# Kernel tuning notes

Measured on AMD Instinct MI355X. Metric: run time of the kernel, lower is better.

Reference implementation:

```python
"""Hybrid decoder layer with parallel head groups (Hymba-style integration).

One layer = pre-RMSNorm -> ONE combined input projection whose columns are
partitioned between two head groups that read the same normalised input:
  group A: differential attention (4 heads, two softmax maps per head, learned lambda,
           per-head RMSNorm, full-head rotary theta=10000), SiLU-gated;
  group B: multi-head latent attention (8 heads, low-rank compressed q and kv,
           decoupled shared rotary key), SiLU-gated;
concatenated over head groups -> ONE output projection -> residual add ->
per-layer embedding p[i] projected to D_MODEL, gated by sigmoid of the residual,
added -> final RMSNorm.

Inputs:  x (BATCH, SEQ, D_MODEL) f32, p (DEPTH, BATCH, SEQ, 256) f32,
         positions (BATCH, SEQ) int32, plus per-layer weights stacked over DEPTH.
Output:  (BATCH, SEQ, D_MODEL).
"""
import math
import jax, jax.numpy as jnp
from jax import lax
import numpy as np

D_MODEL = 1024
BATCH = 8
SEQ = 4096
DEPTH = 1

PLE_DIM = 256
ROPE_THETA = 10000.0
RMS_EPS = 1e-6
Q_BLOCK = 128

D_MIX = D_MODEL
DIFF_WIDTH = D_MIX // 2
DIFF_HEADS = 4
DIFF_HD = DIFF_WIDTH // (2 * DIFF_HEADS)
MLA_WIDTH = D_MIX - DIFF_WIDTH
MLA_HEADS = 8
MLA_NOPE = 64
MLA_ROPE = 32
MLA_V = MLA_WIDTH // MLA_HEADS
MLA_Q_LORA = 384
MLA_KV_LORA = 128
SPLIT_SIZES = (DIFF_WIDTH, DIFF_WIDTH, DIFF_WIDTH, DIFF_WIDTH,
               MLA_Q_LORA, MLA_KV_LORA, MLA_ROPE, MLA_WIDTH)
D_IN = sum(SPLIT_SIZES)


def rms_norm(x, g):
    xf = x.astype(jnp.float32)
    y = xf * lax.rsqrt(jnp.mean(xf * xf, axis=-1, keepdims=True) + RMS_EPS)
    return (y * g.astype(jnp.float32)).astype(x.dtype)


def rope(x, pos):
    d = x.shape[-1]
    inv = ROPE_THETA ** (-jnp.arange(0, d, 2, dtype=jnp.float32) / d)
    ang = pos.astype(jnp.float32)[..., None] * inv
    cos = jnp.cos(ang)[:, :, None, :]
    sin = jnp.sin(ang)[:, :, None, :]
    xf = x.astype(jnp.float32)
    x1, x2 = xf[..., : d // 2], xf[..., d // 2:]
    return jnp.concatenate([x1 * cos - x2 * sin, x2 * cos + x1 * sin], axis=-1).astype(x.dtype)


def to_blocks(t):
    b, s = t.shape[:2]
    return t.reshape(b, s // Q_BLOCK, Q_BLOCK, *t.shape[2:]).swapaxes(0, 1)


def from_blocks(t):
    nb, b, blk = t.shape[:3]
    return t.swapaxes(0, 1).reshape(b, nb * blk, *t.shape[3:])


def causal_probs(scores, start, seq):
    q_idx = start + jnp.arange(Q_BLOCK)
    k_idx = jnp.arange(seq)
    mask = k_idx[None, :] <= q_idx[:, None]
    return jax.nn.softmax(jnp.where(mask, scores, -jnp.inf), axis=-1)


def diff_attention(q, k, v, lam, pos):
    b, s, h, _, d = q.shape
    q = rope(q.reshape(b, s, 2 * h, d), pos).reshape(b, s, h, 2, d)
    k = rope(k.reshape(b, s, 2 * h, d), pos).reshape(b, s, h, 2, d)
    scale = d ** -0.5

    def block(args):
        qb, start = args
        sc = jnp.einsum('bqhmd,bkhmd->mbhqk', qb, k).astype(jnp.float32) * scale
        pr = causal_probs(sc, start, s)
        a = pr[0] - lam * pr[1]
        return jnp.einsum('bhqk,bkhe->bqhe', a.astype(v.dtype), v)

    starts = jnp.arange(s // Q_BLOCK) * Q_BLOCK
    return from_blocks(lax.map(block, (to_blocks(q), starts)))


def mla_attention(q_nope, q_rope, k_nope, k_rope, v):
    s = q_nope.shape[1]
    scale = (MLA_NOPE + MLA_ROPE) ** -0.5

    def block(args):
        qn, qr, start = args
        sc = (jnp.einsum('bqhd,bkhd->bhqk', qn, k_nope)
              + jnp.einsum('bqhr,bkr->bhqk', qr, k_rope)).astype(jnp.float32) * scale
        pr = causal_probs(sc, start, s)
        return jnp.einsum('bhqk,bkhd->bqhd', pr.astype(v.dtype), v)

    starts = jnp.arange(s // Q_BLOCK) * Q_BLOCK
    return from_blocks(lax.map(block, (to_blocks(q_nope), to_blocks(q_rope), starts)))


def setup_inputs(seed: int = 0) -> dict:
    key = jax.random.key(seed)
    ks = jax.random.split(key, 16)
    nrm = jax.random.normal
    f32 = jnp.float32
    x = nrm(ks[0], (BATCH, SEQ, D_MODEL), f32)
    p = nrm(ks[1], (DEPTH, BATCH, SEQ, PLE_DIM), f32)
    offset = jax.random.randint(ks[2], (BATCH, 1), 0, 1024, dtype=jnp.int32)
    positions = (offset + jnp.arange(SEQ, dtype=jnp.int32)[None, :]).astype(jnp.int32)
    norm_g = 1.0 + 0.02 * nrm(ks[3], (DEPTH, D_MODEL), f32)
    w_in = nrm(ks[4], (DEPTH, D_MODEL, D_IN), f32) * D_MODEL ** -0.5
    diff_lambda = 0.1 * nrm(ks[5], (DEPTH, 4, DIFF_HD), f32)
    diff_subln_g = 1.0 + 0.02 * nrm(ks[6], (DEPTH, 2 * DIFF_HD), f32)
    mla_q_norm_g = 1.0 + 0.02 * nrm(ks[7], (DEPTH, MLA_Q_LORA), f32)
    w_uq = nrm(ks[8], (DEPTH, MLA_Q_LORA, MLA_HEADS * (MLA_NOPE + MLA_ROPE)), f32) * MLA_Q_LORA ** -0.5
    mla_kv_norm_g = 1.0 + 0.02 * nrm(ks[9], (DEPTH, MLA_KV_LORA), f32)
    w_ukv = nrm(ks[10], (DEPTH, MLA_KV_LORA, MLA_HEADS * (MLA_NOPE + MLA_V)), f32) * MLA_KV_LORA ** -0.5
    w_out = nrm(ks[11], (DEPTH, D_MIX, D_MODEL), f32) * D_MIX ** -0.5
    w_ple = nrm(ks[12], (DEPTH, PLE_DIM, D_MODEL), f32) * PLE_DIM ** -0.5
    w_ple_gate = nrm(ks[13], (DEPTH, D_MODEL, D_MODEL), f32) * D_MODEL ** -0.5
    final_norm_g = 1.0 + 0.02 * nrm(ks[14], (D_MODEL,), f32)
    return {"x": x, "p": p, "positions": positions, "norm_g": norm_g, "w_in": w_in,
            "diff_lambda": diff_lambda, "diff_subln_g": diff_subln_g,
            "mla_q_norm_g": mla_q_norm_g, "w_uq": w_uq, "mla_kv_norm_g": mla_kv_norm_g,
            "w_ukv": w_ukv, "w_out": w_out, "w_ple": w_ple, "w_ple_gate": w_ple_gate,
            "final_norm_g": final_norm_g}


def reference(x, p, positions, norm_g, w_in, diff_lambda, diff_subln_g, mla_q_norm_g, w_uq,
              mla_kv_norm_g, w_ukv, w_out, w_ple, w_ple_gate, final_norm_g):
    b, s, _ = x.shape
    offsets = [int(o) for o in np.cumsum(SPLIT_SIZES)[:-1]]
    h = x
    for i in range(DEPTH):
        n = rms_norm(h, norm_g[i])
        proj = n @ w_in[i]
        dq, dk, dv, dgate, cq, ckv, kr, mgate = jnp.split(proj, offsets, axis=-1)

        lq1, lk1, lq2, lk2 = diff_lambda[i].astype(jnp.float32)
        lam_init = 0.8 - 0.6 * math.exp(-0.3 * i)
        lam = jnp.exp(jnp.sum(lq1 * lk1)) - jnp.exp(jnp.sum(lq2 * lk2)) + lam_init
        od = diff_attention(dq.reshape(b, s, DIFF_HEADS, 2, DIFF_HD),
                            dk.reshape(b, s, DIFF_HEADS, 2, DIFF_HD),
                            dv.reshape(b, s, DIFF_HEADS, 2 * DIFF_HD), lam, positions)
        od = rms_norm(od, diff_subln_g[i]) * (1.0 - lam_init)
        od = od.reshape(b, s, DIFF_WIDTH) * jax.nn.silu(dgate)

        q = (rms_norm(cq, mla_q_norm_g[i]) @ w_uq[i]).reshape(b, s, MLA_HEADS, MLA_NOPE + MLA_ROPE)
        q_nope = q[..., :MLA_NOPE]
        q_rope = rope(q[..., MLA_NOPE:], positions)
        kv = (rms_norm(ckv, mla_kv_norm_g[i]) @ w_ukv[i]).reshape(b, s, MLA_HEADS, MLA_NOPE + MLA_V)
        k_nope, v = kv[..., :MLA_NOPE], kv[..., MLA_NOPE:]
        k_rope = rope(kr[:, :, None, :], positions)[:, :, 0, :]
        om = mla_attention(q_nope, q_rope, k_nope, k_rope, v).reshape(b, s, MLA_WIDTH)
        om = om * jax.nn.silu(mgate)

        h = h + jnp.concatenate([od, om], axis=-1) @ w_out[i]

        h = h + (p[i] @ w_ple[i]) * jax.nn.sigmoid(h @ w_ple_gate[i])
    return rms_norm(h, final_norm_g)
```

## Files before the change

### kernel.hip

```cpp
#include <hip/hip_runtime.h>
#include <hip/hip_cooperative_groups.h>
#include <cstdio>
#include <cstdint>

namespace cg = cooperative_groups;
typedef unsigned short bf16_t;

constexpr int BATCH = 8, SEQ = 4096, T = BATCH * SEQ, DM = 1024, DIN = 3104, PLE_DIM = 256;
constexpr int OFF_DQ = 0, OFF_DK = 512, OFF_DV = 1024, OFF_DG = 1536, OFF_CQ = 2048, OFF_CKV = 2432, OFF_KR = 2560, OFF_MG = 2592;
constexpr int QLORA = 384, KVLORA = 128, CQP = 512;
constexpr float RMS_EPS = 1e-6f;
constexpr float LOG2E = 1.4426950408889634f;
constexpr float C2D = 0.125f * LOG2E;
constexpr float C2M = 0.10206207261596575f * LOG2E;
constexpr float LAM_INIT = 0.2f;
constexpr int NT = 512;

constexpr size_t MiB = 1u << 20;
constexpr size_t WS_CTL = 0;
constexpr size_t WS_MISC = 1 * MiB;
constexpr size_t WS_SSQQ = 1 * MiB + 65536, WS_SSQKV = WS_SSQQ + 131072, WS_SSQF = WS_SSQKV + 131072;
constexpr size_t WS_CSA = 2 * MiB, WS_CSB = 10 * MiB;
constexpr size_t WS_WIN = 14 * MiB, WS_WPLE = 21 * MiB, WS_WUQ = 22 * MiB, WS_WUKV = 23 * MiB, WS_WOUT = 24 * MiB, WS_WG = 26 * MiB;
constexpr size_t WS_PB = 28 * MiB, WS_CQ = 44 * MiB  , WS_XN = 76 * MiB, WS_OD = WS_XN;
// ... 741 lines not shown
#pragma unroll
    for (int r = 1; r < 16; ++r) pmax = fmaxf(pmax, p0[r]);
#pragma unroll
    for (int r = 0; r < 16; ++r) pmax = fmaxf(pmax, p1[r]);
    { auto rr = __builtin_amdgcn_permlane32_swap(__float_as_uint(pmax), __float_as_uint(pmax), false, false); pmax = fmaxf(__uint_as_float(rr[0]), __uint_as_float(rr[1])); }
    float mn;
    if (__builtin_expect(__all(pmax - m_reg <= THR), 1)) { mn = m_reg; alpha = 1.f; }
    else { mn = fmaxf(m_reg, pmax); alpha = __builtin_amdgcn_exp2f(m_reg - mn); m_reg = mn; }
#pragma unroll
    for (int r = 0; r < 16; ++r) { p0[r] -= mn; p1[r] -= mn; }
#pragma unroll
    for (int r = 0; r < 16; ++r) p0[r] = __builtin_amdgcn_exp2f(p0[r]);
}
__device__ __forceinline__ void finishSM(f32x16& p0, f32x16& p1, float alpha, float& l_reg, bf16x8& pa0, bf16x8& pa1, bf16x8& pa2, bf16x8& pa3) {
#pragma unroll
    for (int r = 0; r < 16; ++r) p1[r] = __builtin_amdgcn_exp2f(p1[r]);
    float ps = 0.f;
#pragma unroll
    for (int r = 0; r < 16; ++r) ps += p0[r];
#pragma unroll
    for (int r = 0; r < 16; ++r) ps += p1[r];
    { auto rr = __builtin_amdgcn_permlane32_swap(__float_as_uint(ps), __float_as_uint(ps), false, false); ps = __uint_as_float(rr[0]) + __uint_as_float(rr[1]); }
    l_reg = l_reg * alpha + ps;
#define PK4(P, BASE, OUT) do { unsigned a0 = cvtpk(P[BASE + 0], P[BASE + 1]), a1 = cvtpk(P[BASE + 2], P[BASE + 3]);   \
    unsigned b0 = cvtpk(P[BASE + 4], P[BASE + 5]), b1 = cvtpk(P[BASE + 6], P[BASE + 7]);                              \
    auto r0 = __builtin_amdgcn_permlane32_swap(a0, b0, false, false); auto r1 = __builtin_amdgcn_permlane32_swap(a1, b1, false, false); \
    u32x4 w = {r0[0], r1[0], r0[1], r1[1]}; OUT = __builtin_bit_cast(bf16x8, w); } while (0)
    PK4(p0, 0, pa0); PK4(p0, 8, pa1); PK4(p1, 0, pa2); PK4(p1, 8, pa3);
#undef PK4
}
__device__ __forceinline__ void cmask(f32x16& p0, f32x16& p1, int jb, int qrel, int hi) {
    const int kb = 64 * jb + 4 * hi;
#pragma unroll
    for (int r = 0; r < 16; ++r) { const int kv = kb + (r & 3) + 8 * (r >> 2); if (kv > qrel) p0[r] = -INFINITY; if (kv + 32 > qrel) p1[r] = -INFINITY; }
}
template <int DQK> __device__ __forceinline__ void qkt(f32x16& p0, f32x16& p1, LAS const unsigned char* kp  , const bf16x8* qr) {
    constexpr int PITCH = 2 * DQK + 16;
    p0 = f32x16{}; p1 = f32x16{};
#pragma unroll
    for (int d0 = 0; d0 < DQK / 16; ++d0) {
        const bf16x8 b0 = *(LAS const bf16x8*)(kp + d0 * 32), b1 = *(LAS const bf16x8*)(kp + 32 * PITCH + d0 * 32);
        p0 = __builtin_amdgcn_mfma_f32_32x32x16_bf16(b0, qr[d0], p0, 0, 0, 0);
        p1 = __builtin_amdgcn_mfma_f32_32x32x16_bf16(b1, qr[d0], p1, 0, 0, 0); }
}
template <int NCB> __device__ __forceinline__ int v_st(int k, int c) { const int kk = (k & ~0xC) | ((k & 4) << 1) | ((k & 8) >> 1); return ((kk >> 3) * NCB + (c >> 5)) * 512 + ((kk & 7) * 32 + (c & 31)) * 2; }
__device__ __forceinline__ int v_rd_base(int lane) { return ((lane & 3) << 3) | (((lane >> 2) & 3) << 6) | (((lane >> 4) & 1) << 5) | (((lane >> 5) & 1) << 8); }
template <int OFF> __device__ __forceinline__ s16x4 tr_read(int vb) { s16x4 r; asm volatile("ds_read_b64_tr_b16 %0, %1 offset:%2" : "=&v"(r) : "v"(vb), "i"(OFF) : "memory"); return r; }
template <int NCB, int D0> __device__ __forceinline__ void pv_one(f32x16& od, int vb, bf16x8 pa0, bf16x8 pa1, bf16x8 pa2, bf16x8 pa3) {
    constexpr int KS = 2 * NCB * 512, HF = NCB * 512, B0 = D0 * 512;
    const s16x4 l0 = tr_read<B0>(vb), h0 = tr_read<B0 + HF>(vb), l1 = tr_read<B0 + KS>(vb), h1 = tr_read<B0 + KS + HF>(vb);
    const s16x4 l2 = tr_read<B0 + 2 * KS>(vb), h2 = tr_read<B0 + 2 * KS + HF>(vb), l3 = tr_read<B0 + 3 * KS>(vb), h3 = tr_read<B0 + 3 * KS + HF>(vb);
    asm volatile("s_waitcnt lgkmcnt(0)" ::: "memory"); SBAR();
#define PK(L, H) (bf16x8){L[0], L[1], L[2], L[3], H[0], H[1], H[2], H[3]}
    od = __builtin_amdgcn_mfma_f32_32x32x16_bf16(pa0, PK(l0, h0), od, 0, 0, 0);
    od = __builtin_amdgcn_mfma_f32_32x32x16_bf16(pa1, PK(l1, h1), od, 0, 0, 0);
    od = __builtin_amdgcn_mfma_f32_32x32x16_bf16(pa2, PK(l2, h2), od, 0, 0, 0);
    od = __builtin_amdgcn_mfma_f32_32x32x16_bf16(pa3, PK(l3, h3), od, 0, 0, 0);
#undef PK
}
template <int NCB> __device__ __forceinline__ void pv_all(f32x16* o, int vb, bf16x8 pa0, bf16x8 pa1, bf16x8 pa2, bf16x8 pa3) {
    pv_one<NCB, 0>(o[0], vb, pa0, pa1, pa2, pa3); pv_one<NCB, 1>(o[1], vb, pa0, pa1, pa2, pa3);
    if constexpr (NCB == 4) { pv_one<NCB, 2>(o[2], vb, pa0, pa1, pa2, pa3); pv_one<NCB, 3>(o[3], vb, pa0, pa1, pa2, pa3); }
}

template <int DQK, int DV, int VP, int KIND>
__device__ __forceinline__ void attn_unit(const bf16_t* Qh, const bf16_t* Kh, const bf16_t* Vh, int qb, bf16_t* OUT, const bf16_t* GATE, LAS unsigned char* lds) {
    constexpr int NCB = DV / 32, NKS = DQK / 16, PITCH = 2 * DQK + 16, NKCH = DQK / 8, KCHUNKS = 64 * NKCH, NKI = (KCHUNKS + NT - 1) / NT, NVI = (64 * DV / 8) / NT;
    const int tid = tid_op(), lane = tid & 63, r32 = lane & 31, hi = lane >> 5; const int wid = __builtin_amdgcn_readfirstlane(tid >> 6);
    LAS float* wsf = (LAS float*)(lds + WS_OFF) + wid * 64; LAS float* li_l = wsf; LAS float* al_l = wsf + 32;
    const int q0 = qb * 256, NTL = (q0 + 256) / 64;
    float m_reg = -1e30f, l_reg = 0.f; f32x16 o[NCB]; bf16x8 qr[NKS];
#pragma unroll
    for (int d = 0; d < NCB; ++d) o[d] = f32x16{};
    { const bf16_t* Qw = Qh + (size_t)(q0 + wid * 32 + r32) * DQK + hi * 8;
#pragma unroll
      for (int d0 = 0; d0 < NKS; ++d0) qr[d0] = *(const bf16x8*)(Qw + d0 * 16); }
    int kgo[NKI], klo[NKI];
#pragma unroll
    for (int i = 0; i < NKI; ++i) { const int id = (tid + i * NT < KCHUNKS) ? tid + i * NT : tid; const int row = id / NKCH, ch = id % NKCH; kgo[i] = row * DQK + ch * 8; klo[i] = K_OFF + row * PITCH + ch * 16; }
    int vgo[NVI], vlo[NVI];
#pragma unroll
    for (int i = 0; i < NVI; ++i) { const int id = tid + i * NT; const int key = id / (DV / 8), c = (id % (DV / 8)) * 8; vgo[i] = key * VP + c; vlo[i] = V_OFF + v_st<NCB>(key, c); }
    bf16x8 ks[2][NKI], vs[2][NVI];
#define SLOAD(sl, t) do { const bf16_t* kt_ = Kh + (size_t)(t) * 64 * DQK; const bf16_t* vt_ = Vh + (size_t)(t) * 64 * VP; \
    _Pragma("unroll") for (int i_ = 0; i_ < NKI; ++i_) ks[sl][i_] = *(const bf16x8*)(kt_ + kgo[i_]); \
    _Pragma("unroll") for (int i_ = 0; i_ < NVI; ++i_) vs[sl][i_] = *(const bf16x8*)(vt_ + vgo[i_]); } while (0)
#define SWRITE(b, sl) do { LAS unsigned char* bb_ = lds + (b) * BUF_BYTES; \
    _Pragma("unroll") for (int i_ = 0; i_ < NKI; ++i_) *(LAS bf16x8*)(bb_ + klo[i_]) = ks[sl][i_]; \
    _Pragma("unroll") for (int i_ = 0; i_ < NVI; ++i_) *(LAS bf16x8*)(bb_ + vlo[i_]) = vs[sl][i_]; } while (0)
#define RESC(a) do { if (__any((a) < 1.f)) { if (hi == 0) al_l[r32] = (a); asm volatile("s_waitcnt lgkmcnt(0)" ::: "memory"); \
    _Pragma("unroll") for (int d_ = 0; d_ < NCB; ++d_) _Pragma("unroll") for (int r_ = 0; r_ < 16; ++r_) o[d_][r_] *= al_l[crow(r_, hi)]; } } while (0)
#define CMASK(P0, P1, t) do { const int jb_ = (t) - (NTL - 4); if (jb_ >= 0) cmask(P0, P1, jb_, qrel, hi); } while (0)
    LAS const unsigned char* kp0 = lds + K_OFF + r32 * PITCH + hi * 16; LAS const unsigned char* kp1 = kp0 + BUF_BYTES;
    const int vb0 = (int)(uintptr_t)(lds + V_OFF) + v_rd_base(lane), vb1 = vb0 + BUF_BYTES;
    const int qrel = wid * 32 + r32;
    f32x16 pA0, pA1, pB0, pB1; float alA, alB; bf16x8 pa0, pa1, pa2, pa3;
    SLOAD(0, 0); SWRITE(0, 0); __syncthreads();
    qkt<DQK>(pA0, pA1, kp0, qr); CMASK(pA0, pA1, 0); partialSM(pA0, pA1, m_reg, alA);
    SLOAD(1, 1); SLOAD(0, 2);
    SWRITE(1, 1); __syncthreads();
#pragma unroll 1
    for (int j = 1; j + 1 < NTL; j += 2) {
        SBAR(); qkt<DQK>(pB0, pB1, kp1, qr);
        finishSM(pA0, pA1, alA, l_reg, pa0, pa1, pa2, pa3); SBAR();
        SLOAD(1, j + 2); SBAR();
        pv_all<NCB>(o, vb0, pa0, pa1, pa2, pa3); CMASK(pB0, pB1, j); partialSM(pB0, pB1, m_reg, alB);
        __syncthreads(); SWRITE(0, 0);
        RESC(alB); __syncthreads();
        SBAR(); qkt<DQK>(pA0, pA1, kp0, qr);
        finishSM(pB0, pB1, alB, l_reg, pa0, pa1, pa2, pa3); SBAR();
        if (j + 3 < NTL) SLOAD(0, j + 3); SBAR();
        pv_all<NCB>(o, vb1, pa0, pa1, pa2, pa3); CMASK(pA0, pA1, j + 1); partialSM(pA0, pA1, m_reg, alA);
        __syncthreads(); SWRITE(1, 1);
        RESC(alA); __syncthreads();
    }
    SBAR(); qkt<DQK>(pB0, pB1, kp1, qr);
    finishSM(pA0, pA1, alA, l_reg, pa0, pa1, pa2, pa3); SBAR();
    pv_all<NCB>(o, vb0, pa0, pa1, pa2, pa3); CMASK(pB0, pB1, NTL - 1); partialSM(pB0, pB1, m_reg, alB);
    RESC(alB);
    finishSM(pB0, pB1, alB, l_reg, pa0, pa1, pa2, pa3); SBAR();
    pv_all<NCB>(o, vb1, pa0, pa1, pa2, pa3);
    if (hi == 0) li_l[r32] = l_reg; asm volatile("s_waitcnt lgkmcnt(0)" ::: "memory");
    float rli[16];
#pragma unroll
    for (int r = 0; r < 16; ++r) rli[r] = __builtin_amdgcn_rcpf(li_l[crow(r, hi)]);
    __syncthreads();
    LAS bf16_t* stg = (LAS bf16_t*)(lds + wid * 8192);
#pragma unroll
    for (int r = 0; r < 16; ++r) { const int orow = crow(r, hi);
#pragma unroll
        for (int d0 = 0; d0 < NCB; ++d0) stg[orow * DV + d0 * 32 + r32] = (bf16_t)f2bf(o[d0][r] * rli[r]); }
    asm volatile("s_waitcnt lgkmcnt(0)" ::: "memory");
    constexpr int CPR = DV / 8;
#pragma unroll
    for (int i = 0; i < (32 * CPR) / 64; ++i) { const int id = i * 64 + lane, row = id / CPR, ch = id % CPR; u32x4 v = *(LAS const u32x4*)(stg + row * DV + ch * 8);
        const size_t ro = (size_t)(q0 + wid * 32 + row);
        if constexpr (KIND == 0) { *(u32x4*)(OUT + ro * 128 + ch * 8) = v; }
        else { const u32x4 g = *(const u32x4*)(GATE + ro * 1024 + ch * 8); u32x4 w;
            w.x = cvtpk(__uint_as_float(v.x << 16) * __uint_as_float(g.x << 16), __uint_as_float(v.x & 0xffff0000u) * __uint_as_float(g.x & 0xffff0000u));
            w.y = cvtpk(__uint_as_float(v.y << 16) * __uint_as_float(g.y << 16), __uint_as_float(v.y & 0xffff0000u) * __uint_as_float(g.y & 0xffff0000u));
            w.z = cvtpk(__uint_as_float(v.z << 16) * __uint_as_float(g.z << 16), __uint_as_float(v.z & 0xffff0000u) * __uint_as_float(g.z & 0xffff0000u));
            w.w = cvtpk(__uint_as_float(v.w << 16) * __uint_as_float(g.w << 16), __uint_as_float(v.w & 0xffff0000u) * __uint_as_float(g.w & 0xffff0000u));
            *(u32x4*)(OUT + ro * 1024 + ch * 8) = w; } }
    asm volatile("s_waitcnt lgkmcnt(0)" ::: "memory");
    __syncthreads();
#undef SLOAD
#undef SWRITE
#undef RESC
#undef CMASK
}
#undef SBAR
}

__device__ __forceinline__ void phase2_mfma(const Params& P, LAS unsigned char* lds) {
    const bf16_t* QD = (const bf16_t*)(P.ws + WS_QD); const bf16_t* KD = (const bf16_t*)(P.ws + WS_KD); const bf16_t* VD = (const bf16_t*)(P.ws + WS_VD);
    const bf16_t* QM = (const bf16_t*)(P.ws + WS_QM); const bf16_t* KM = (const bf16_t*)(P.ws + WS_KM); const bf16_t* VM = (const bf16_t*)(P.ws + WS_VM);
    const bf16_t* G = (const bf16_t*)(P.ws + WS_G); bf16_t* OD = (bf16_t*)(P.ws + WS_OD); bf16_t* YC = (bf16_t*)(P.ws + WS_YCAT);
    const int Gn = (int)gridDim.x, bx = (int)blockIdx.x, vcu = (Gn % 8 == 0) ? (bx % 8) * (Gn / 8) + bx / 8 : bx;
#pragma unroll 1
    for (int pr = vcu; pr < 1024; pr += Gn) {
        const int kind = pr >> 9, rem = pr & 511, bh = rem >> 3, sidx = rem & 7, b = bh >> 3, hh = bh & 7;
#pragma unroll 1
        for (int half = 0; half < 2; ++half) {
            const int qb = half == 0 ? 15 - sidx : sidx;
            if (kind == 0) att::attn_unit<64, 128, 128, 0>(QD + (size_t)bh * SEQ * 64, KD + (size_t)bh * SEQ * 64, VD + (size_t)(b * 4 + (hh >> 1)) * SEQ * 128, qb, OD + (size_t)bh * SEQ * 128, nullptr, lds);
            else att::attn_unit<96, 64, 64, 1>(QM + (size_t)bh * SEQ * 96, KM + (size_t)bh * SEQ * 96, VM + (size_t)bh * SEQ * 64, qb, YC + (size_t)b * SEQ * 1024 + 512 + hh * 64, G + (size_t)b * SEQ * 1024 + 512 + hh * 64, lds);
        }
    }
}

#define GAS __attribute__((address_space(1)))
constexpr int CW_BAR = 4096;
constexpr int LDSCTL_OFF = 131072, MISC_OFF = LDSCTL_OFF + 320;
#define XB_TMO      128
#define XB_XCNT(j)  (256  + 64 * (j))
#define XB_XSUB(j)  (1280 + 64 * (j))
#define XB_XGEN(j)  (2304 + 64 * (j))
#define XB_TOP      3328
#define XB_TOPGEN   3392
#define XCD_BAR_WORDS 3456
#define XB_SPIN_CAP (1u << 18)

__device__ __forceinline__ unsigned xb_ld(unsigned* p)              { return __hip_atomic_load(p, __ATOMIC_RELAXED, __HIP_MEMORY_SCOPE_AGENT); }
__device__ __forceinline__ unsigned xb_add(unsigned* p, unsigned v) { return __hip_atomic_fetch_add(p, v, __ATOMIC_RELAXED, __HIP_MEMORY_SCOPE_AGENT); }
__device__ __forceinline__ unsigned xb_xcc_id() { return (unsigned)__builtin_amdgcn_s_getreg((3 << 11) | 20) & 0xFu; }
#define XB_SPIN(cond, bar) do { unsigned _sp = 0; while (cond) { __builtin_amdgcn_s_sleep(1); \
    if ((++_sp & 255u) == 0u) { if (xb_ld(&(bar)[XB_TMO])) break; if (_sp > XB_SPIN_CAP) { atomicAdd(&(bar)[XB_TMO], 1u); break; } } } } while (0)

struct XcdBarrier {
    unsigned* bar; unsigned x;
    volatile LAS unsigned* st;
};

__device__ __forceinline__ XcdBarrier xcd_barrier_post(unsigned* bar, volatile LAS unsigned* st) {
    XcdBarrier b; b.bar = bar; b.x = xb_xcc_id(); b.st = st;
    if (threadIdx.x == 0) (void)xb_add(&bar[XB_XCNT(b.x)], 1u);
    return b;
}
__device__ __forceinline__ void xcd_barrier_complete(unsigned* bar, unsigned x, unsigned& nloc, unsigned& nx) {
    const unsigned G = gridDim.x * gridDim.y * gridDim.z;
    unsigned sum, cnt, mine, sp = 0u;
    for (;;) {
        sum = 0u; cnt = 0u; mine = 0u;
#pragma unroll
        for (unsigned j = 0; j < 16; ++j) { const unsigned c = xb_ld(&bar[XB_XCNT(j)]); sum += c; cnt += (c > 0u) ? 1u : 0u; mine = (j == x) ? c : mine; }
        if (sum == G) break;
        __builtin_amdgcn_s_sleep(1);
        if ((++sp & 255u) == 0u) { if (xb_ld(&bar[XB_TMO])) break; if (sp > XB_SPIN_CAP) { atomicAdd(&bar[XB_TMO], 1u); break; } }
    }
    nloc = mine > 0u ? mine : 1u; nx = cnt > 0u ? cnt : 1u;
}

__device__ __forceinline__ void xcd_barrier(const XcdBarrier& b) {
    asm volatile("s_waitcnt vmcnt(0)" ::: "memory");
    __syncthreads();
    if (threadIdx.x == 0) {
        unsigned* bar = b.bar;
        __builtin_amdgcn_s_waitcnt(0);
        unsigned nloc = b.st[0], nx = b.st[1];
        if (nloc == 0u) { xcd_barrier_complete(bar, b.x, nloc, nx); b.st[0] = nloc; b.st[1] = nx; }
        const unsigned old = xb_add(&bar[XB_XSUB(b.x)], 1u);
        const unsigned gen = old / nloc;
        if (old + 1u == (gen + 1u) * nloc) {
            __builtin_amdgcn_fence(__ATOMIC_RELEASE, "agent");
            asm volatile("s_waitcnt vmcnt(0)" ::: "memory");
            const unsigned og = xb_add(&bar[XB_TOP], 1u);
            const unsigned tg = og / nx;
            if (og + 1u == (tg + 1u) * nx) xb_add(&bar[XB_TOPGEN], 1u);
            else XB_SPIN(xb_ld(&bar[XB_TOPGEN]) == tg, bar);
            __builtin_amdgcn_fence(__ATOMIC_ACQUIRE, "agent");
            xb_add(&bar[XB_XGEN(b.x)], 1u);
            asm volatile("s_waitcnt vmcnt(0)" ::: "memory");
        } else {
            XB_SPIN(xb_ld(&bar[XB_XGEN(b.x)]) == gen, bar);
            __builtin_amdgcn_fence(__ATOMIC_ACQUIRE, "agent");
            asm volatile("s_waitcnt vmcnt(0)" ::: "memory");
        }
    }
    __syncthreads();
}

#ifndef OPT_P1
#define OPT_P1 1
#endif
#ifndef OPT_P2
#define OPT_P2 1
#endif
#ifndef OPT_P15
#define OPT_P15 1
#endif
#ifndef OPT_P3
#define OPT_P3 1
#endif
#ifndef OPT_P4
#define OPT_P4 1
#endif
constexpr int LDS_BYTES = 147456;
__global__ void __launch_bounds__(NT, 2) fwd_megakernel(Params P) {
    extern __shared__ __attribute__((aligned(16))) unsigned char lds_raw[];
    LAS unsigned char* lds = (LAS unsigned char*)lds_raw;
    float* smem = (float*)lds_raw;
    cg::grid_group grid = cg::this_grid();
    const int bid = blockIdx.x, nb = gridDim.x;
    for (int u = threadIdx.x; u < (LDS_BYTES - LDSCTL_OFF) / 4; u += NT) ((LAS unsigned*)(lds + LDSCTL_OFF))[u] = 0u;
    __syncthreads();
    const XcdBarrier bar = xcd_barrier_post((unsigned*)(P.ws + WS_CTL) + CW_BAR, (volatile LAS unsigned*)(lds + MISC_OFF) + 8);
    phase0(P, bid, nb);
    phase0_weights(P, bid, nb, lds);
    grid.sync();
#if OPT_P1
    phase1_gemm(P, lds);
#else
    phase1_naive(P, bid, nb, smem);
#endif
    xcd_barrier(bar);
#if OPT_P15
    phase15_gemm(P, lds);
#else
    phase15_naive(P, bid, nb, smem);
#endif
    xcd_barrier(bar);
#if OPT_P2
    phase2_mfma(P, lds);
#else
    phase2_naive(P, bid, nb, smem);
#endif
    xcd_barrier(bar);
    phase25_naive(P, bid, nb);
    xcd_barrier(bar);
#if OPT_P3
    phase3_gemm(P, lds);
#else
    phase3_naive(P, bid, nb, smem);
#endif
    xcd_barrier(bar);
#if OPT_P4
    phase4_gemm(P, lds);
#else
    phase4_naive(P, bid, nb, smem);
#endif
    xcd_barrier(bar);
    phase5(P, bid, nb);
}

extern "C" void kernel_launch(void* const* d_in, const int* in_sizes, int n_in, void* d_out, int out_size, void* d_ws, size_t ws_size, hipStream_t stream) {
    if (n_in != 15 || out_size != T * DM || ws_size < WS_END) { fprintf(stderr, "kernel_launch: unexpected shapes (n_in %d out %d ws %zu)\n", n_in, out_size, ws_size); return; }
    static int grid_blocks = 0;
    if (!grid_blocks) {
        int dev = 0, cus = 0, per_cu = 0;
        (void)hipGetDevice(&dev);
        (void)hipDeviceGetAttribute(&cus, hipDeviceAttributeMultiprocessorCount, dev);
        if (hipFuncSetAttribute((const void*)fwd_megakernel, hipFuncAttributeMaxDynamicSharedMemorySize, LDS_BYTES) != hipSuccess) { fprintf(stderr, "kernel_launch: hipFuncSetAttribute failed\n"); return; }
        if (hipOccupancyMaxActiveBlocksPerMultiprocessor(&per_cu, (const void*)fwd_megakernel, NT, LDS_BYTES) != hipSuccess || per_cu < 1) { fprintf(stderr, "kernel_launch: occupancy query says %d blocks/CU\n", per_cu); return; }
        grid_blocks = cus;
    }
    Params P{};
    P.x = (const float*)d_in[0]; P.p = (const float*)d_in[1]; P.pos = (const int*)d_in[2]; P.norm_g = (const float*)d_in[3]; P.w_in = (const float*)d_in[4];
    P.diff_lambda = (const float*)d_in[5]; P.subln_g = (const float*)d_in[6]; P.qn_g = (const float*)d_in[7]; P.w_uq = (const float*)d_in[8]; P.kvn_g = (const float*)d_in[9];
    P.w_ukv = (const float*)d_in[10]; P.w_out = (const float*)d_in[11]; P.w_ple = (const float*)d_in[12]; P.w_gate = (const float*)d_in[13]; P.final_g = (const float*)d_in[14];
    P.out = (float*)d_out; P.ws = (unsigned char*)d_ws;
    if (hipMemsetAsync((char*)d_ws + WS_CTL, 0, 65536, stream) != hipSuccess) { fprintf(stderr, "kernel_launch: memset failed\n"); return; }
    void* args[] = {&P};
    hipError_t e = hipLaunchCooperativeKernel((void*)fwd_megakernel, dim3(grid_blocks), dim3(NT), args, LDS_BYTES, stream);
    if (e != hipSuccess) fprintf(stderr, "cooperative launch failed: %s (grid %d)\n", hipGetErrorString(e), grid_blocks);
}
```

Measured before the change: 1.357 ms.

## Fuse differential-attention combine, subnorm and gating into a pipelined attention phase

Adds a new attention phase in which each diff-attention unit computes both softmax maps for a head and parks the first result in LDS. It then applies the lambda combine, the per-head RMSNorm and the SiLU gate in registers before storing, which removes the separate phase25 pass and one grid barrier. The attention inner loop becomes a three-slot K/V ring fed by global-to-LDS DMA, with lazy max rescaling that skips the rescale unless the running max grows past a threshold. LDS use grows to 160 KiB, and the lazy-max trick leans on a headroom assumption in fp32 exp2.

```diff
diff --git a/kernel.hip b/kernel.hip
--- a/kernel.hip
+++ b/kernel.hip
@@ -917,6 +917,223 @@
 #undef SBAR
 }
 
+namespace att2 {
+using att::bf16x8; using att::s16x4; using att::f32x16; using att::crow; using att::cvtpk; using att::cmask; using att::tr_read;
+#define SBAR() __builtin_amdgcn_sched_barrier(0)
+#define WAIT_BAR(N) asm volatile("s_waitcnt vmcnt(" #N ") lgkmcnt(0)\n\ts_barrier" ::: "memory")
+constexpr float THR = 8.f;
+__device__ __forceinline__ void glds16(const void* gsrc, unsigned lds_dst) { unsigned keep;
+    asm volatile("s_mov_b32 %0, m0\n\ts_mov_b32 m0, %2\n\ts_nop 0\n\tglobal_load_lds_dwordx4 %1, off\n\ts_mov_b32 m0, %0" : "=&s"(keep) : "v"(gsrc), "s"(lds_dst) : "memory"); }
+__device__ __forceinline__ void partialSM(f32x16& p0, f32x16& p1, float& m_reg, float& alpha) {
+    float pmax = p0[0];
+#pragma unroll
+    for (int r = 1; r < 16; ++r) pmax = fmaxf(pmax, p0[r]);
+#pragma unroll
+    for (int r = 0; r < 16; ++r) pmax = fmaxf(pmax, p1[r]);
+    { auto rr = __builtin_amdgcn_permlane32_swap(__float_as_uint(pmax), __float_as_uint(pmax), false, false); pmax = fmaxf(__uint_as_float(rr[0]), __uint_as_float(rr[1])); }
+    float mn;
+    if (__builtin_expect(__all(pmax - m_reg <= THR), 1)) { mn = m_reg; alpha = 1.f; }
+    else { mn = fmaxf(m_reg, pmax); alpha = __builtin_amdgcn_exp2f(m_reg - mn); m_reg = mn; }
+#pragma unroll
+    for (int r = 0; r < 16; ++r) { p0[r] -= mn; p1[r] -= mn; }
+#pragma unroll
+    for (int r = 0; r < 16; ++r) p0[r] = __builtin_amdgcn_exp2f(p0[r]);
+}
+__device__ __forceinline__ void finishSM(f32x16& p0, f32x16& p1, float alpha, float& l_reg, bf16x8& pa0, bf16x8& pa1, bf16x8& pa2, bf16x8& pa3) {
+#pragma unroll
+    for (int r = 0; r < 16; ++r) p1[r] = __builtin_amdgcn_exp2f(p1[r]);
+    float ps = 0.f;
+#pragma unroll
+    for (int r = 0; r < 16; ++r) ps += p0[r];
+#pragma unroll
+    for (int r = 0; r < 16; ++r) ps += p1[r];
+    { auto rr = __builtin_amdgcn_permlane32_swap(__float_as_uint(ps), __float_as_uint(ps), false, false); ps = __uint_as_float(rr[0]) + __uint_as_float(rr[1]); }
+    l_reg = l_reg * alpha + ps;
+#define PK8(P, B) __builtin_bit_cast(bf16x8, (u32x4){cvtpk(P[B], P[B + 1]), cvtpk(P[B + 2], P[B + 3]), cvtpk(P[B + 4], P[B + 5]), cvtpk(P[B + 6], P[B + 7])})
+    pa0 = PK8(p0, 0); pa1 = PK8(p0, 8); pa2 = PK8(p1, 0); pa3 = PK8(p1, 8);
+#undef PK8
+}
+template <int NKS> __device__ __forceinline__ void qkt(f32x16& p0, f32x16& p1, LAS const unsigned char* kp  , const bf16x8* qr) {
+    p0 = f32x16{}; p1 = f32x16{};
+#pragma unroll
+    for (int d0 = 0; d0 < NKS; ++d0) {
+        const bf16x8 b0 = *(LAS const bf16x8*)(kp + d0 * 2048), b1 = *(LAS const bf16x8*)(kp + d0 * 2048 + 512);
+        p0 = __builtin_amdgcn_mfma_f32_32x32x16_bf16(b0, qr[d0], p0, 0, 0, 0);
+        p1 = __builtin_amdgcn_mfma_f32_32x32x16_bf16(b1, qr[d0], p1, 0, 0, 0); }
+}
+template <int D0> __device__ __forceinline__ void pv_one(f32x16& od, int vb, bf16x8 pa0, bf16x8 pa1, bf16x8 pa2, bf16x8 pa3) {
+    constexpr int B0 = D0 * 4096;
+    const s16x4 l0 = tr_read<B0>(vb), h0 = tr_read<B0 + 512>(vb), l1 = tr_read<B0 + 1024>(vb), h1 = tr_read<B0 + 1536>(vb);
+    const s16x4 l2 = tr_read<B0 + 2048>(vb), h2 = tr_read<B0 + 2560>(vb), l3 = tr_read<B0 + 3072>(vb), h3 = tr_read<B0 + 3584>(vb);
+    asm volatile("s_waitcnt lgkmcnt(0)" ::: "memory"); SBAR();
+#define PK(L, H) (bf16x8){L[0], L[1], L[2], L[3], H[0], H[1], H[2], H[3]}
+    od = __builtin_amdgcn_mfma_f32_32x32x16_bf16(pa0, PK(l0, h0), od, 0, 0, 0);
+    od = __builtin_amdgcn_mfma_f32_32x32x16_bf16(pa1, PK(l1, h1), od, 0, 0, 0);
+    od = __builtin_amdgcn_mfma_f32_32x32x16_bf16(pa2, PK(l2, h2), od, 0, 0, 0);
+    od = __builtin_amdgcn_mfma_f32_32x32x16_bf16(pa3, PK(l3, h3), od, 0, 0, 0);
+#undef PK
+}
+template <int NCB> __device__ __forceinline__ void pv_all(f32x16* o, int vb, bf16x8 pa0, bf16x8 pa1, bf16x8 pa2, bf16x8 pa3) {
+    pv_one<0>(o[0], vb, pa0, pa1, pa2, pa3); pv_one<1>(o[1], vb, pa0, pa1, pa2, pa3);
+    if constexpr (NCB == 4) { pv_one<2>(o[2], vb, pa0, pa1, pa2, pa3); pv_one<3>(o[3], vb, pa0, pa1, pa2, pa3); }
+}
+template <int DQK, int DV> struct Geo {
+    static constexpr int NCB = DV / 32, NKS = DQK / 16, NKCH = DQK / 8, KSLOT = NKCH * 1024, VSLOT = NCB * 4096, K_OFF = 0, V_OFF = 3 * KSLOT, WS_OFF = V_OFF + 3 * VSLOT, STG_OFF = WS_OFF + 2048;
+    static constexpr int NKI = (NKCH + 7) / 8, NVI = (NCB * 4) / 8, NDMA = NKI + NVI;
+};
+template <int DQK, int DV, int VP>
+__device__ __forceinline__ void attn_pass(const bf16_t* Qh, const bf16_t* Kh, const bf16_t* Vh, int qb, LAS unsigned char* lds, f32x16 (&o)[DV / 32], float (&rli)[16]) {
+    typedef Geo<DQK, DV> Gm; constexpr int NCB = Gm::NCB, NKS = Gm::NKS, NKI = Gm::NKI, NVI = Gm::NVI, KSLOT = Gm::KSLOT, VSLOT = Gm::VSLOT;
+    static_assert(Gm::NDMA == 3, "the ring waits below count 3 LDS-DMA pieces per wave and step (NVI of them V pieces)");
+    const int tid = tid_op(), lane = tid & 63, r32 = lane & 31, hi = lane >> 5; const int wid = __builtin_amdgcn_readfirstlane(tid >> 6);
+    LAS float* wsf = (LAS float*)(lds + Gm::WS_OFF) + wid * 64; LAS float* li_l = wsf; LAS float* al_l = wsf + 32;
+    const unsigned lds0 = (unsigned)(uintptr_t)lds;
+    const int q0 = qb * 256, NTL = (q0 + 256) / 64;
+    const bf16_t* ksrc[NKI]; unsigned kdst[NKI]; const bf16_t* vsrc[NVI]; unsigned vdst[NVI];
+#pragma unroll
+    for (int i = 0; i < NKI; ++i) { const int c = (wid + 8 * i < Gm::NKCH) ? wid + 8 * i : wid; ksrc[i] = Kh + (size_t)lane * DQK + c * 8; kdst[i] = lds0 + Gm::K_OFF + c * 1024; }
+#pragma unroll
+    for (int i = 0; i < NVI; ++i) { const int pi = wid + 8 * i, dblk = pi >> 2, kq = pi & 3; vsrc[i] = Vh + (size_t)(16 * kq + (lane >> 2)) * VP + dblk * 32 + (lane & 3) * 8; vdst[i] = lds0 + Gm::V_OFF + pi * 1024; }
+#define DMA_K(t, so) do { _Pragma("unroll") for (int i_ = 0; i_ < NKI; ++i_) glds16(ksrc[i_] + (size_t)(t) * 64 * DQK, (unsigned)__builtin_amdgcn_readfirstlane(kdst[i_] + (so) * KSLOT)); } while (0)
+#define DMA_V(t, so) do { _Pragma("unroll") for (int i_ = 0; i_ < NVI; ++i_) glds16(vsrc[i_] + (size_t)(t) * 64 * VP, (unsigned)__builtin_amdgcn_readfirstlane(vdst[i_] + (so) * VSLOT)); } while (0)
+    DMA_K(0, 0); DMA_V(0, 0); DMA_K(1, 1);
+    float m_reg = -1e30f, l_reg = 0.f; bf16x8 qr[NKS];
+#pragma unroll
+    for (int d = 0; d < NCB; ++d) o[d] = f32x16{};
+    { const bf16_t* Qw = Qh + (size_t)(q0 + wid * 32 + r32) * DQK + hi * 8;
+#pragma unroll
+      for (int d0 = 0; d0 < NKS; ++d0) qr[d0] = *(const bf16x8*)(Qw + d0 * 16); }
+    LAS const unsigned char* kp0 = lds + Gm::K_OFF + hi * 1024 + r32 * 16;
+    const int vb0 = (int)lds0 + Gm::V_OFF + ((lane >> 4) & 1) * 32 + (lane & 3) * 8 + (4 * hi + ((lane & 15) >> 2)) * 64;
+    const int qrel = wid * 32 + r32;
+#define RESC(a) do { if (__any((a) < 1.f)) { if (hi == 0) al_l[r32] = (a); asm volatile("s_waitcnt lgkmcnt(0)" ::: "memory"); \
+    _Pragma("unroll") for (int d_ = 0; d_ < NCB; ++d_) _Pragma("unroll") for (int r_ = 0; r_ < 16; ++r_) o[d_][r_] *= al_l[crow(r_, hi)]; } } while (0)
+#define CMASK(P0, P1, t) do { const int jb_ = (t) - (NTL - 4); if (jb_ >= 0) cmask(P0, P1, jb_, qrel, hi); } while (0)
+    int sp = 2, sc = 0, sn = 1;
+#define ROT() do { const int t_ = sp; sp = sc; sc = sn; sn = t_; } while (0)
+    f32x16 pA0, pA1, pB0, pB1; float alA, alB; bf16x8 pa0, pa1, pa2, pa3;
+    asm volatile("s_waitcnt vmcnt(0)" ::: "memory"); __builtin_amdgcn_s_barrier();
+    DMA_K(2, sp); DMA_V(1, sn);
+    qkt<NKS>(pA0, pA1, kp0 + sc * KSLOT, qr); CMASK(pA0, pA1, 0); partialSM(pA0, pA1, m_reg, alA);
+    WAIT_BAR(3); ROT();
+#define STEP(C0, C1, alC, P0, P1, alP, t) do { \
+    if ((t) + 2 < NTL) DMA_K((t) + 2, sp); if ((t) + 1 < NTL) DMA_V((t) + 1, sn); \
+    SBAR(); qkt<NKS>(C0, C1, kp0 + sc * KSLOT, qr); \
+    finishSM(P0, P1, alP, l_reg, pa0, pa1, pa2, pa3); SBAR(); \
+    pv_all<NCB>(o, vb0 + sp * VSLOT, pa0, pa1, pa2, pa3); CMASK(C0, C1, t); partialSM(C0, C1, m_reg, alC); \
+    RESC(alC); \
+    if ((t) + 2 < NTL) { WAIT_BAR(3); } else if ((t) + 1 < NTL) { if (NVI == 2) { WAIT_BAR(2); } else { WAIT_BAR(1); } } else { WAIT_BAR(0); } \
+    ROT(); } while (0)
+#pragma unroll 1
+    for (int t = 1; t + 1 < NTL; t += 2) { STEP(pB0, pB1, alB, pA0, pA1, alA, t); STEP(pA0, pA1, alA, pB0, pB1, alB, t + 1); }
+    STEP(pB0, pB1, alB, pA0, pA1, alA, NTL - 1);
+    finishSM(pB0, pB1, alB, l_reg, pa0, pa1, pa2, pa3); SBAR();
+    pv_all<NCB>(o, vb0 + sp * VSLOT, pa0, pa1, pa2, pa3);
+    if (hi == 0) li_l[r32] = l_reg; asm volatile("s_waitcnt lgkmcnt(0)" ::: "memory");
+#pragma unroll
+    for (int r = 0; r < 16; ++r) rli[r] = __builtin_amdgcn_rcpf(li_l[crow(r, hi)]);
+    WAIT_BAR(0);
+#undef DMA_K
+#undef DMA_V
+#undef RESC
+#undef CMASK
+#undef ROT
+#undef STEP
+}
+template <int DV, bool GATED>
+__device__ __forceinline__ void store_rows(LAS const bf16_t* stg, bf16_t* out, const bf16_t* gate, int pitch, int lane) {
+    constexpr int CPR = DV / 8;
+#pragma unroll
+    for (int i = 0; i < (32 * CPR) / 64; ++i) { const int id = i * 64 + lane, row = id / CPR, ch = id % CPR; const u32x4 v = *(LAS const u32x4*)(stg + row * DV + ch * 8);
+        if constexpr (!GATED) { *(u32x4*)(out + (size_t)row * pitch + ch * 8) = v; }
+        else { const u32x4 g = *(const u32x4*)(gate + (size_t)row * pitch + ch * 8); u32x4 w;
+            w.x = cvtpk(__uint_as_float(v.x << 16) * __uint_as_float(g.x << 16), __uint_as_float(v.x & 0xffff0000u) * __uint_as_float(g.x & 0xffff0000u));
+            w.y = cvtpk(__uint_as_float(v.y << 16) * __uint_as_float(g.y << 16), __uint_as_float(v.y & 0xffff0000u) * __uint_as_float(g.y & 0xffff0000u));
+            w.z = cvtpk(__uint_as_float(v.z << 16) * __uint_as_float(g.z << 16), __uint_as_float(v.z & 0xffff0000u) * __uint_as_float(g.z & 0xffff0000u));
+            w.w = cvtpk(__uint_as_float(v.w << 16) * __uint_as_float(g.w << 16), __uint_as_float(v.w & 0xffff0000u) * __uint_as_float(g.w & 0xffff0000u));
+            *(u32x4*)(out + (size_t)row * pitch + ch * 8) = w; } }
+}
+__device__ __forceinline__ void mla_unit(const bf16_t* Qh, const bf16_t* Kh, const bf16_t* Vh, int qb, bf16_t* YC, const bf16_t* G, LAS unsigned char* lds) {
+    typedef Geo<96, 64> Gm; f32x16 o[2]; float rli[16];
+    attn_pass<96, 64, 64>(Qh, Kh, Vh, qb, lds, o, rli);
+    const int tid = tid_op(), lane = tid & 63, r32 = lane & 31, hi = lane >> 5; const int wid = __builtin_amdgcn_readfirstlane(tid >> 6);
+    LAS bf16_t* stg = (LAS bf16_t*)(lds + Gm::STG_OFF + wid * 4096);
+#pragma unroll
+    for (int r = 0; r < 16; ++r) { const int orow = crow(r, hi);
+#pragma unroll
+        for (int d0 = 0; d0 < 2; ++d0) stg[orow * 64 + d0 * 32 + r32] = (bf16_t)f2bf(o[d0][r] * rli[r]); }
+    asm volatile("s_waitcnt lgkmcnt(0)" ::: "memory");
+    const size_t ro = (size_t)(qb * 256 + wid * 32) * 1024;
+    store_rows<64, true>(stg, YC + ro, G + ro, 1024, lane);
+    asm volatile("s_waitcnt lgkmcnt(0)" ::: "memory");
+    __syncthreads();
+}
+__device__ __forceinline__ void diff_unit(const bf16_t* Q0, const bf16_t* K0, const bf16_t* Vh, int qb, bf16_t* YC, const bf16_t* G, const float* subln_g, float lam, LAS unsigned char* lds) {
+    typedef Geo<64, 128> Gm; f32x16 o[4]; float rli[16];
+    const int tid = tid_op(), lane = tid & 63, r32 = lane & 31, hi = lane >> 5; const int wid = __builtin_amdgcn_readfirstlane(tid >> 6);
+    LAS unsigned* park = (LAS unsigned*)(lds + Gm::STG_OFF + wid * 8192);
+    attn_pass<64, 128, 128>(Q0, K0, Vh, qb, lds, o, rli);
+#pragma unroll
+    for (int r = 0; r < 16; r += 2)
+#pragma unroll
+        for (int d0 = 0; d0 < 4; ++d0) park[((r >> 1) * 4 + d0) * 64 + lane] = cvtpk(o[d0][r] * rli[r], o[d0][r + 1] * rli[r + 1]);
+    attn_pass<64, 128, 128>(Q0 + (size_t)SEQ * 64, K0 + (size_t)SEQ * 64, Vh, qb, lds, o, rli);
+    asm volatile("s_waitcnt lgkmcnt(0)" ::: "memory");
+    float ss[16];
+#pragma unroll
+    for (int r = 0; r < 16; r += 2) { float s0 = 0.f, s1 = 0.f;
+#pragma unroll
+        for (int d0 = 0; d0 < 4; ++d0) { const unsigned w = park[((r >> 1) * 4 + d0) * 64 + lane];
+            const float a = __uint_as_float(w << 16) - lam * (o[d0][r] * rli[r]), b = __uint_as_float(w & 0xffff0000u) - lam * (o[d0][r + 1] * rli[r + 1]);
+            o[d0][r] = a; o[d0][r + 1] = b; s0 += a * a; s1 += b * b; }
+        ss[r] = s0; ss[r + 1] = s1; }
+#pragma unroll
+    for (int r = 0; r < 16; ++r) { float v = ss[r];
+        v += __shfl_xor(v, 1); v += __shfl_xor(v, 2); v += __shfl_xor(v, 4); v += __shfl_xor(v, 8); v += __shfl_xor(v, 16);
+        ss[r] = __builtin_amdgcn_rsqf(v * (1.f / 128.f) + RMS_EPS) * (1.f - LAM_INIT); }
+    float gcol[4];
+#pragma unroll
+    for (int d0 = 0; d0 < 4; ++d0) gcol[d0] = subln_g[d0 * 32 + r32];
+    asm volatile("s_waitcnt lgkmcnt(0)" ::: "memory");
+    LAS bf16_t* stg = (LAS bf16_t*)park;
+#pragma unroll
+    for (int r = 0; r < 16; ++r) { const int orow = crow(r, hi);
+#pragma unroll
+        for (int d0 = 0; d0 < 4; ++d0) stg[orow * 128 + d0 * 32 + r32] = (bf16_t)f2bf(o[d0][r] * ss[r] * gcol[d0]); }
+    asm volatile("s_waitcnt lgkmcnt(0)" ::: "memory");
+    const size_t ro = (size_t)(qb * 256 + wid * 32) * 1024;
+    store_rows<128, true>(stg, YC + ro, G + ro, 1024, lane);
+    asm volatile("s_waitcnt lgkmcnt(0)" ::: "memory");
+    __syncthreads();
+}
+#undef SBAR
+#undef WAIT_BAR
+}
+
+__device__ __forceinline__ void phase2_v2(const Params& P, LAS unsigned char* lds) {
+    const bf16_t* QD = (const bf16_t*)(P.ws + WS_QD); const bf16_t* KD = (const bf16_t*)(P.ws + WS_KD); const bf16_t* VD = (const bf16_t*)(P.ws + WS_VD);
+    const bf16_t* QM = (const bf16_t*)(P.ws + WS_QM); const bf16_t* KM = (const bf16_t*)(P.ws + WS_KM); const bf16_t* VM = (const bf16_t*)(P.ws + WS_VM);
+    const bf16_t* G = (const bf16_t*)(P.ws + WS_G); bf16_t* YC = (bf16_t*)(P.ws + WS_YCAT);
+    const float lam = ((const float*)(P.ws + WS_MISC))[0];
+    const int Gn = (int)gridDim.x, bx = (int)blockIdx.x, vcu = (Gn % 8 == 0) ? (bx % 8) * (Gn / 8) + bx / 8 : bx;
+#pragma unroll 1
+    for (int it = vcu; it < 256 + 512; it += Gn) {
+        if (it < 256) {
+            const int bh4 = it >> 3, sidx = it & 7, b = bh4 >> 2, h = bh4 & 3;
+#pragma unroll 1
+            for (int half = 0; half < 2; ++half) { const int qb = half == 0 ? 15 - sidx : sidx;
+                att2::diff_unit(QD + (size_t)(b * 8 + 2 * h) * SEQ * 64, KD + (size_t)(b * 8 + 2 * h) * SEQ * 64, VD + (size_t)(b * 4 + h) * SEQ * 128, qb,
+                                YC + (size_t)b * SEQ * 1024 + h * 128, G + (size_t)b * SEQ * 1024 + h * 128, P.subln_g, lam, lds); }
+        } else {
+            const int rem = it - 256, bh = rem >> 3, sidx = rem & 7, b = bh >> 3, hh = bh & 7;
+#pragma unroll 1
+            for (int half = 0; half < 2; ++half) { const int qb = half == 0 ? 15 - sidx : sidx;
+                att2::mla_unit(QM + (size_t)bh * SEQ * 96, KM + (size_t)bh * SEQ * 96, VM + (size_t)bh * SEQ * 64, qb, YC + (size_t)b * SEQ * 1024 + 512 + hh * 64, G + (size_t)b * SEQ * 1024 + 512 + hh * 64, lds); }
+        }
+    }
+    __syncthreads();
+}
+
 __device__ __forceinline__ void phase2_mfma(const Params& P, LAS unsigned char* lds) {
     const bf16_t* QD = (const bf16_t*)(P.ws + WS_QD); const bf16_t* KD = (const bf16_t*)(P.ws + WS_KD); const bf16_t* VD = (const bf16_t*)(P.ws + WS_VD);
     const bf16_t* QM = (const bf16_t*)(P.ws + WS_QM); const bf16_t* KM = (const bf16_t*)(P.ws + WS_KM); const bf16_t* VM = (const bf16_t*)(P.ws + WS_VM);
@@ -936,7 +1153,7 @@
 
 #define GAS __attribute__((address_space(1)))
 constexpr int CW_BAR = 4096;
-constexpr int LDSCTL_OFF = 131072, MISC_OFF = LDSCTL_OFF + 320;
+constexpr int LDSCTL_OFF = 162816, MISC_OFF = LDSCTL_OFF + 320;
 #define XB_TMO      128
 #define XB_XCNT(j)  (256  + 64 * (j))
 #define XB_XSUB(j)  (1280 + 64 * (j))
@@ -1009,7 +1226,7 @@
 #define OPT_P1 1
 #endif
 #ifndef OPT_P2
-#define OPT_P2 1
+#define OPT_P2 2
 #endif
 #ifndef OPT_P15
 #define OPT_P15 1
@@ -1020,7 +1237,7 @@
 #ifndef OPT_P4
 #define OPT_P4 1
 #endif
-constexpr int LDS_BYTES = 147456;
+constexpr int LDS_BYTES = 163840;
 __global__ void __launch_bounds__(NT, 2) fwd_megakernel(Params P) {
     extern __shared__ __attribute__((aligned(16))) unsigned char lds_raw[];
     LAS unsigned char* lds = (LAS unsigned char*)lds_raw;
@@ -1045,14 +1262,20 @@
     phase15_naive(P, bid, nb, smem);
 #endif
     xcd_barrier(bar);
-#if OPT_P2
+#if OPT_P2 == 2
+    phase2_v2(P, lds);
+    xcd_barrier(bar);
+#elif OPT_P2
     phase2_mfma(P, lds);
-#else
-    phase2_naive(P, bid, nb, smem);
-#endif
     xcd_barrier(bar);
     phase25_naive(P, bid, nb);
     xcd_barrier(bar);
+#else
+    phase2_naive(P, bid, nb, smem);
+    xcd_barrier(bar);
+    phase25_naive(P, bid, nb);
+    xcd_barrier(bar);
+#endif
 #if OPT_P3
     phase3_gemm(P, lds);
 #else
```

New measurement: 1.291 ms. 1.05x faster.
